# Performance work log

Hardware: AMD Instinct MI355X
Metric: run time of the kernel (lower is better)

The kernel has to match this reference:

```python
import jax, jax.numpy as jnp
from jax import lax
import numpy as np

D_MODEL = 2048
BATCH = 2
SEQ = 4096
DEPTH = 4
DEC_BATCH = 32
DEC_SEQ = 8
PAST_LEN = 16384

A_HEADS = 16
A_KV_HEADS = 2
A_GROUP = A_HEADS // A_KV_HEADS
A_HEAD_DIM = 64
A_WIDTH = A_HEADS * A_HEAD_DIM
A_KV_WIDTH = A_KV_HEADS * A_HEAD_DIM
WINDOW = 128
CHUNK = 128
B_GROUPS = 4
B_WIDTH = D_MODEL - A_WIDTH
B_GROUP_DIM = B_WIDTH // B_GROUPS
EVEN_IN = 2 * A_WIDTH + 2 * A_KV_WIDTH + 3 * B_WIDTH
EVEN_OUT = A_WIDTH + B_WIDTH
R_HEADS = 8
R_KEY_DIM = D_MODEL // R_HEADS
R_VAL_DIM = 2 * R_KEY_DIM
R_K_WIDTH = R_HEADS * R_KEY_DIM
R_V_WIDTH = R_HEADS * R_VAL_DIM
R_CHUNK = 128
RET_IN = 2 * R_K_WIDTH + 2 * R_V_WIDTH
MEM_LEN = 256
X_HEADS = 4
X_HEAD_DIM = 128
X_WIDTH = X_HEADS * X_HEAD_DIM

N_ATTN_LAYERS = (DEPTH + 1) // 2
N_RET_LAYERS = DEPTH // 2
EPS = 1e-6
NEG_INF = -1e30
F32 = jnp.float32


def rmsnorm(x, g):
    x32 = x.astype(F32)
    y = x32 * lax.rsqrt(jnp.mean(x32 * x32, axis=-1, keepdims=True) + EPS)
    return (y * g.astype(F32)).astype(x.dtype)


def standardize(x):
    x32 = x.astype(F32)
    xc = x32 - jnp.mean(x32, axis=-1, keepdims=True)
    return xc * lax.rsqrt(jnp.mean(xc * xc, axis=-1, keepdims=True) + EPS)


def alibi_slopes():
    return jnp.exp2(-8.0 * (jnp.arange(A_HEADS, dtype=F32) + 1.0) / A_HEADS)


def retention_log_decay():
    return jnp.log1p(-jnp.exp2(-5.0 - jnp.arange(R_HEADS, dtype=F32)))


def sink_window_attention(q, k, v, q_pos, k_pos, sinks):
    s = jnp.einsum('bnqkgd,bnskd->bnkgqs', q.astype(F32), k.astype(F32)) * (A_HEAD_DIM ** -0.5)
    dist = q_pos[:, :, None] - k_pos[:, None, :]
    valid = (dist >= 0) & (dist < WINDOW) & (k_pos[:, None, :] >= 0)
    slopes = alibi_slopes().reshape(A_KV_HEADS, A_GROUP)[None, None, :, :, None, None]
    s = jnp.where(valid[None, :, None, None], s - slopes * dist.astype(F32)[None, :, None, None], NEG_INF)
    sink = sinks.astype(F32).reshape(A_KV_HEADS, A_GROUP)[None, None, :, :, None, None]
    m = jnp.maximum(jnp.max(s, axis=-1, keepdims=True), sink)
    p = jnp.exp(s - m)
    denom = jnp.sum(p, axis=-1, keepdims=True) + jnp.exp(sink - m)
    return jnp.einsum('bnkgqs,bnskd->bnqkgd', p / denom, v.astype(F32))


def spatial_gate(u, v, w_s, b_s):
    tc = v.shape[2]
    causal = jnp.tril(jnp.ones((tc, tc), dtype=bool))
    ws = jnp.where(causal[None], w_s[:, :tc, :tc].astype(F32), 0.0)
    mixed = jnp.einsum('gij,bnjgc->bnigc', ws, v.astype(F32)) + b_s[:, :tc].astype(F32).T[:, :, None]
    return u.astype(F32) * mixed


def split_even(z):
    sizes = (A_WIDTH, A_KV_WIDTH, A_KV_WIDTH, A_WIDTH, B_WIDTH, B_WIDTH, B_WIDTH)
    idx = [int(i) for i in np.cumsum(sizes)[:-1]]
    return jnp.split(z, idx, axis=-1)


def even_output(x, a, ga, bo, gb, w_out):
    mixed = jnp.concatenate([jax.nn.silu(ga.astype(F32)) * a, jax.nn.silu(gb.astype(F32)) * bo], axis=-1)
    return x + mixed.astype(x.dtype) @ w_out


def shift_band(t):
    prev = jnp.concatenate([jnp.zeros_like(t[:, :1]), t[:, :-1]], axis=1)
    return jnp.concatenate([prev, t], axis=2)


def even_layer_prompt(x, g_mix, w_in, sinks, w_s, b_s, lnv_g, lnv_b, w_out):
    bsz, seq, _ = x.shape
    q, k, v, ga, u, vb, gb = split_even(rmsnorm(x, g_mix) @ w_in)
    nb = seq // WINDOW
    k = k.reshape(bsz, seq, A_KV_HEADS, A_HEAD_DIM)
    v = v.reshape(bsz, seq, A_KV_HEADS, A_HEAD_DIM)
    kb = shift_band(k.reshape(bsz, nb, WINDOW, A_KV_HEADS, A_HEAD_DIM))
    vbk = shift_band(v.reshape(bsz, nb, WINDOW, A_KV_HEADS, A_HEAD_DIM))
    pos = jnp.arange(seq, dtype=jnp.int32).reshape(nb, WINDOW)
    k_pos = jnp.concatenate([pos - WINDOW, pos], axis=1)
    qb = q.reshape(bsz, nb, WINDOW, A_KV_HEADS, A_GROUP, A_HEAD_DIM)
    a = sink_window_attention(qb, kb, vbk, pos, k_pos, sinks).reshape(bsz, seq, A_WIDTH)
    vn = standardize(vb) * lnv_g.astype(F32) + lnv_b.astype(F32)
    gshape = (bsz, seq // CHUNK, CHUNK, B_GROUPS, B_GROUP_DIM)
    bo = spatial_gate(u.reshape(gshape), vn.reshape(gshape), w_s, b_s).reshape(bsz, seq, B_WIDTH)
    return even_output(x, a, ga, bo, gb, w_out), k[:, -WINDOW:], v[:, -WINDOW:]


def even_layer_sample(x, win_k, win_v, g_mix, w_in, sinks, w_s, b_s, lnv_g, lnv_b, w_out):
    bsz, t, _ = x.shape
    q, k, v, ga, u, vb, gb = split_even(rmsnorm(x, g_mix) @ w_in)
    kk = jnp.concatenate([win_k.astype(x.dtype), k.reshape(bsz, t, A_KV_HEADS, A_HEAD_DIM)], axis=1)
    vv = jnp.concatenate([win_v.astype(x.dtype), v.reshape(bsz, t, A_KV_HEADS, A_HEAD_DIM)], axis=1)
    q_pos = (PAST_LEN + jnp.arange(t, dtype=jnp.int32))[None]
    k_pos = (PAST_LEN - WINDOW + jnp.arange(WINDOW + t, dtype=jnp.int32))[None]
    qb = q.reshape(bsz, 1, t, A_KV_HEADS, A_GROUP, A_HEAD_DIM)
    a = sink_window_attention(qb, kk[:, None], vv[:, None], q_pos, k_pos, sinks).reshape(bsz, t, A_WIDTH)
    vn = standardize(vb) * lnv_g.astype(F32) + lnv_b.astype(F32)
    gshape = (bsz, 1, t, B_GROUPS, B_GROUP_DIM)
    bo = spatial_gate(u.reshape(gshape), vn.reshape(gshape), w_s, b_s).reshape(bsz, t, B_WIDTH)
    y = even_output(x, a, ga, bo, gb, w_out)
    return y, kk[:, -WINDOW:], vv[:, -WINDOW:], vn.astype(x.dtype)


def retention_chunk(state, q, k, v, log_g):
    t = q.shape[1]
    i = jnp.arange(t, dtype=F32)
    rel = i[:, None] - i[None, :]
    decay = jnp.where(rel[None] >= 0, jnp.exp(jnp.maximum(rel, 0.0)[None] * log_g[:, None, None]), 0.0)
    scores = jnp.einsum('bthd,bshd->bhts', q, k) * decay[None]
    inner = jnp.einsum('bhts,bshe->bthe', scores, v)
    q_decay = jnp.exp((i[:, None] + 1.0) * log_g[None, :])
    cross = jnp.einsum('bthd,bhde->bthe', q * q_decay[None, :, :, None], state)
    k_decay = jnp.exp((t - 1.0 - i)[:, None] * log_g[None, :])
    new_state = jnp.exp(t * log_g)[None, :, None, None] * state + jnp.einsum('bshd,bshe->bhde', k * k_decay[None, :, :, None], v)
    return new_state, inner + cross


def split_ret(z, bsz, t):
    q, k, v, g = jnp.split(z, [R_K_WIDTH, 2 * R_K_WIDTH, 2 * R_K_WIDTH + R_V_WIDTH], axis=-1)
    q = q.reshape(bsz, t, R_HEADS, R_KEY_DIM).astype(F32)
    k = k.reshape(bsz, t, R_HEADS, R_KEY_DIM).astype(F32) * (R_KEY_DIM ** -0.5)
    v = v.reshape(bsz, t, R_HEADS, R_VAL_DIM).astype(F32)
    return q, k, v, g


def ret_output(x, o, g, w_out):
    bsz, t = x.shape[0], x.shape[1]
    on = standardize(o).reshape(bsz, t, R_V_WIDTH)
    return x + (jax.nn.silu(g.astype(F32)) * on).astype(x.dtype) @ w_out


def odd_layer_prompt(x, g_mix, w_in, w_out):
    bsz, seq, _ = x.shape
    q, k, v, g = split_ret(rmsnorm(x, g_mix) @ w_in, bsz, seq)
    log_g = retention_log_decay()
    nc = seq // R_CHUNK

    def to_chunks(a):
        return a.reshape(bsz, nc, R_CHUNK, a.shape[2], a.shape[3]).swapaxes(0, 1)

    def step(state, qkv):
        qc, kc, vc = qkv
        return retention_chunk(state, qc, kc, vc, log_g)

    state0 = jnp.zeros((bsz, R_HEADS, R_KEY_DIM, R_VAL_DIM), F32)
    state, o = lax.scan(step, state0, (to_chunks(q), to_chunks(k), to_chunks(v)))
    o = o.swapaxes(0, 1).reshape(bsz, seq, R_HEADS, R_VAL_DIM)
    return ret_output(x, o, g, w_out), state.astype(x.dtype)


def odd_layer_sample(x, state, g_mix, w_in, w_out):
    bsz, t, _ = x.shape
    q, k, v, g = split_ret(rmsnorm(x, g_mix) @ w_in, bsz, t)
    new_state, o = retention_chunk(state.astype(F32), q, k, v, retention_log_decay())
    return ret_output(x, o, g, w_out), new_state.astype(state.dtype)


def memory_kv(mem, g_mem, w_k, w_v):
    bsz, m, _ = mem.shape
    h = rmsnorm(mem, g_mem)
    return (h @ w_k).reshape(bsz, m, X_HEADS, X_HEAD_DIM), (h @ w_v).reshape(bsz, m, X_HEADS, X_HEAD_DIM)


def cross_attend(x, g, w_q, w_o, mem_k, mem_v):
    bsz, t, _ = x.shape
    q = (rmsnorm(x, g) @ w_q).reshape(bsz, t, X_HEADS, X_HEAD_DIM)
    s = jnp.einsum('bthd,bmhd->bhtm', q.astype(F32), mem_k.astype(F32)) * (X_HEAD_DIM ** -0.5)
    p = jax.nn.softmax(s, axis=-1)
    o = jnp.einsum('bhtm,bmhd->bthd', p, mem_v.astype(F32)).reshape(bsz, t, X_WIDTH)
    return x + o.astype(x.dtype) @ w_o


def setup_inputs(seed: int = 0) -> dict:
    key = jax.random.key(seed)
    ks = iter(jax.random.split(key, 32))

    def nrm(shape, scale):
        return scale * jax.random.normal(next(ks), shape, F32)

    na, nr = N_ATTN_LAYERS, N_RET_LAYERS
    return {
        'x_prompt': nrm((BATCH, SEQ, D_MODEL), 1.0),
        'x_sample': nrm((DEC_BATCH, DEC_SEQ, D_MODEL), 1.0),
        'cache_win_k': nrm((na, DEC_BATCH, WINDOW, A_KV_HEADS, A_HEAD_DIM), 1.0),
        'cache_win_v': nrm((na, DEC_BATCH, WINDOW, A_KV_HEADS, A_HEAD_DIM), 1.0),
        'state_ret': nrm((nr, DEC_BATCH, R_HEADS, R_KEY_DIM, R_VAL_DIM), 0.3),
        'cache_mem_k': nrm((DEPTH, DEC_BATCH, MEM_LEN, X_HEADS, X_HEAD_DIM), 1.0),
        'cache_mem_v': nrm((DEPTH, DEC_BATCH, MEM_LEN, X_HEADS, X_HEAD_DIM), 1.0),
        'mem_prompt': nrm((BATCH, MEM_LEN, D_MODEL), 1.0),
        'norm_mix': 1.0 + nrm((DEPTH, D_MODEL), 0.02),
        'w_in_even': nrm((na, D_MODEL, EVEN_IN), D_MODEL ** -0.5),
        'attn_sinks': nrm((na, A_HEADS), 1.0),
        'w_spatial': nrm((na, B_GROUPS, CHUNK, CHUNK), CHUNK ** -0.5),
        'b_spatial': 1.0 + nrm((na, B_GROUPS, CHUNK), 0.1),
        'norm_v_g': 1.0 + nrm((na, B_WIDTH), 0.02),
        'norm_v_b': nrm((na, B_WIDTH), 0.02),
        'w_out_even': nrm((na, EVEN_OUT, D_MODEL), EVEN_OUT ** -0.5),
        'w_in_ret': nrm((nr, D_MODEL, RET_IN), D_MODEL ** -0.5),
        'w_out_ret': nrm((nr, R_V_WIDTH, D_MODEL), R_V_WIDTH ** -0.5),
        'norm_cross': 1.0 + nrm((DEPTH, D_MODEL), 0.02),
        'norm_mem': 1.0 + nrm((DEPTH, D_MODEL), 0.02),
        'w_xq': nrm((DEPTH, D_MODEL, X_WIDTH), D_MODEL ** -0.5),
        'w_xk': nrm((DEPTH, D_MODEL, X_WIDTH), D_MODEL ** -0.5),
        'w_xv': nrm((DEPTH, D_MODEL, X_WIDTH), D_MODEL ** -0.5),
        'w_xo': nrm((DEPTH, X_WIDTH, D_MODEL), X_WIDTH ** -0.5),
        'norm_final': 1.0 + nrm((D_MODEL,), 0.02),
    }


def reference(x_prompt, x_sample, cache_win_k, cache_win_v, state_ret, cache_mem_k, cache_mem_v, mem_prompt,
              norm_mix, w_in_even, attn_sinks, w_spatial, b_spatial, norm_v_g, norm_v_b, w_out_even,
              w_in_ret, w_out_ret, norm_cross, norm_mem, w_xq, w_xk, w_xv, w_xo, norm_final):
    xp, xs = x_prompt, x_sample
    wkp, wvp, rsp, mkp, mvp = [], [], [], [], []
    wks, wvs, rss, cvs = [], [], [], []
# ... rest of the reference not shown
```

## Files before the change

kernel.hip:

```cpp
#include <hip/hip_runtime.h>
#include <hip/hip_cooperative_groups.h>
#include <cstdio>
#include <cstdint>
namespace cg = cooperative_groups;
namespace pg8 {
#define PG8_LAS __attribute__((address_space(3)))
typedef unsigned short bf16_t;
typedef short bf16x8 __attribute__((ext_vector_type(8)));
typedef float f32x4 __attribute__((ext_vector_type(4)));
typedef unsigned u32x4 __attribute__((ext_vector_type(4)));
constexpr int BM = 256, BK = 64, HALF = 128, HTB = HALF * BK * 2  , STAGE_BYTES = 8 * HTB, NXCD = 8, WGM = 8;

__host__ __device__ __forceinline__ int lds_byte(int r, int c) { const int st = (r >> 4) * 2 + (c >> 5), rr = r & 15, cc = c & 31, ob = rr * 64 + cc * 2; return st * 1024 + (ob ^ (((ob >> 9) & 1) << 5)); }
__host__ __device__ __forceinline__ void stage_rc(int b, int& R, int& C) { const int st = b / 1024, sb = b % 1024, swz = sb ^ (((sb >> 9) & 1) << 5); R = (st >> 1) * 16 + swz / 64; C = (st & 1) * 32 + (swz % 64) / 2; }
__host__ __device__ __forceinline__ int perm32(int rho) { const int n = rho >> 4, i = rho & 15; return 8 * (i >> 2) + 4 * n + (i & 3); }

struct Unit { int pm, pn; };
struct Gemm { const bf16_t* A; const bf16_t* Bt; int M, N, K, ld; };

struct StaticOrder {
    int nM, nN, nwg, G, c;
    __host__ __device__ void init(int M, int N, int G_, int c_) { nM = M / BM; nN = N / BM; nwg = nM * nN; G = G_; c = c_; }
    __host__ __device__ bool next(int i, Unit& u) const {
        const long L = (long)i * G + c; if (L >= nwg) return false;
// ... 550 lines not shown
        if (ks < nks) {
            const int j0 = 32 * ks + 8 * g;
            const float* wp = w_s + ((size_t)gr * 128 + i) * 128 + j0;
            const f32x4 a = *(const f32x4*)wp, c = *(const f32x4*)(wp + 4);
            w.x = pk2(j0 + 0 <= i ? a[0] : 0.f, j0 + 1 <= i ? a[1] : 0.f); w.y = pk2(j0 + 2 <= i ? a[2] : 0.f, j0 + 3 <= i ? a[3] : 0.f);
            w.z = pk2(j0 + 4 <= i ? c[0] : 0.f, j0 + 5 <= i ? c[1] : 0.f); w.w = pk2(j0 + 6 <= i ? c[2] : 0.f, j0 + 7 <= i ? c[3] : 0.f);
        }
        bfr[ks] = as_bf16x8(w);
    }
    const float bias = b_s[gr * 128 + i];
    const size_t tok = tok0 + i;
    u32x2 uq[16], gq[16];
#pragma unroll
    for (int ct = 0; ct < 16; ++ct) { const int col = gr * 256 + 16 * ct + 4 * g; uq[ct] = *(const u32x2*)(z + tok * EIN + 2304 + col); gq[ct] = *(const u32x2*)(z + tok * EIN + 4352 + col); }
#pragma unroll
    for (int ct = 0; ct < 16; ++ct) {
        f32x4 acc = {0.f, 0.f, 0.f, 0.f};
#pragma unroll
        for (int ks = 0; ks < 4; ++ks)
            if (ks < nks) {
                LAS unsigned char* ap = vn + (32 * ks + 8 * g + q4) * 528 + (16 * ct + 4 * p4) * 2;
                const bf16x8 a = tr_read8(ap, ap + 4 * 528);
                acc = MFMA16(a, bfr[ks], acc);
            }
        const int col = gr * 256 + 16 * ct + 4 * g;
        const u32x2 uw = uq[ct], gw = gq[ct];
        u32x2 w;
        w.x = pk2(bf_lo(gw.x) * bf_lo(uw.x) * (acc[0] + bias), bf_hi(gw.x) * bf_hi(uw.x) * (acc[1] + bias));
        w.y = pk2(bf_lo(gw.y) * bf_lo(uw.y) * (acc[2] + bias), bf_hi(gw.y) * bf_hi(uw.y) * (acc[3] + bias));
        *(u32x2*)(mix + tok * 2048 + 1024 + col) = w;
    }
    __syncthreads();
}

__device__ __forceinline__ void gate_sample_item(const bf16_t* z, bf16_t* mix, float* cvs  , const float* w_s, const float* b_s,
                                                 const float* lnv_g, const float* lnv_b, int it, int lane) {
    const int cq = it & 7, b = it >> 3, gr = cq >> 1;
    const size_t tok0 = (size_t)T_P + b * 8;
    const int c = cq * 128 + 2 * lane;
    float vn0[8], vn1[8];
#pragma unroll
    for (int j = 0; j < 8; ++j) {
        const bf16_t* vp = z + (tok0 + j) * EIN + 3328 + lane * 16;
        const u32x4 a = *(const u32x4*)vp, cc = *(const u32x4*)(vp + 8);
        float v[16] = {bf_lo(a.x), bf_hi(a.x), bf_lo(a.y), bf_hi(a.y), bf_lo(a.z), bf_hi(a.z), bf_lo(a.w), bf_hi(a.w),
                       bf_lo(cc.x), bf_hi(cc.x), bf_lo(cc.y), bf_hi(cc.y), bf_lo(cc.z), bf_hi(cc.z), bf_lo(cc.w), bf_hi(cc.w)};
        float s = 0.f;
#pragma unroll
        for (int e = 0; e < 16; ++e) s += v[e];
        const float mean = wave_sum(s) * (1.0f / 1024.0f);
        float q = 0.f;
#pragma unroll
        for (int e = 0; e < 16; ++e) { const float d = v[e] - mean; q += d * d; }
        const float rstd = rsqrtf(wave_sum(q) * (1.0f / 1024.0f) + EPSN);
        const unsigned xw = *(const unsigned*)(z + (tok0 + j) * EIN + 3328 + c);
        vn0[j] = (bf_lo(xw) - mean) * rstd * lnv_g[c] + lnv_b[c];
        vn1[j] = (bf_hi(xw) - mean) * rstd * lnv_g[c + 1] + lnv_b[c + 1];
        *(f32x2*)(cvs + ((size_t)b * 8 + j) * 1024 + c) = (f32x2){vn0[j], vn1[j]};
    }
#pragma unroll
    for (int t = 0; t < 8; ++t) {
        float m0 = b_s[gr * 128 + t], m1 = m0;
#pragma unroll
        for (int j = 0; j < 8; ++j)
            if (j <= t) { const float w = w_s[((size_t)gr * 128 + t) * 128 + j]; m0 += w * vn0[j]; m1 += w * vn1[j]; }
        const unsigned uw = *(const unsigned*)(z + (tok0 + t) * EIN + 2304 + c), gw = *(const unsigned*)(z + (tok0 + t) * EIN + 4352 + c);
        *(unsigned*)(mix + (tok0 + t) * 2048 + 1024 + c) = pk2(bf_lo(gw) * bf_lo(uw) * m0, bf_hi(gw) * bf_hi(uw) * m1);
    }
}

__device__ __forceinline__ void ret_prompt_item(LAS unsigned char* lds, const bf16_t* z, bf16_t* o, float* state_out, int item, int tid) {
    const int et = item & 7, h = (item >> 3) & 7, b = item >> 6;
    const int wave = tid >> 6, lane = tid & 63, l15 = lane & 15, g = lane >> 4, q4 = l15 >> 2, p4 = lane & 3;
    const float lg = log1pf(-exp2f(-5.0f - (float)h));
    LAS unsigned char* Kn = lds;
    LAS unsigned char* Vn = lds + 67584;
    LAS unsigned char* Vd = Vn + 18432;
    LAS unsigned char* St = Vd + 18432;
    for (int idx = tid; idx < 33792 / 4; idx += NTHREADS) ((LAS unsigned*)St)[idx] = 0u;
    f32x4 accS[4][2];
#pragma unroll
    for (int e4 = 0; e4 < 4; ++e4) { accS[e4][0] = (f32x4){0.f, 0.f, 0.f, 0.f}; accS[e4][1] = (f32x4){0.f, 0.f, 0.f, 0.f}; }
    const float g128 = expf(128.0f * lg);
    const int itw = (wave < 4) ? wave : 11 - wave;
    const int i = 16 * itw + l15;
    const float qd = expf((float)(i + 1) * lg);
    const float lg2 = lg * 1.44269504089f;
    u32x4 kreg[8], vreg[2];
    {
        const size_t tk = (size_t)b * SEQL;
#pragma unroll
        for (int r = 0; r < 8; ++r) { const int idx = tid + 512 * r, row = idx >> 5, ch = idx & 31; kreg[r] = *(const u32x4*)(z + (tk + row) * RIN + 2048 + h * 256 + ch * 8); }
#pragma unroll
        for (int r = 0; r < 2; ++r) { const int idx = tid + 512 * r, row = idx >> 3, ch = idx & 7; vreg[r] = *(const u32x4*)(z + (tk + row) * RIN + 4096 + h * 512 + et * 64 + ch * 8); }
    }
    for (int c = 0; c < 32; ++c) {
        const size_t tok0 = (size_t)b * SEQL + c * 128;
        bf16x8 qf[8];
#pragma unroll
        for (int ks = 0; ks < 8; ++ks) qf[ks] = *(const bf16x8*)(z + (tok0 + i) * RIN + h * 256 + 32 * ks + 8 * g);
        __syncthreads();
#pragma unroll
        for (int r = 0; r < 8; ++r) { const int idx = tid + 512 * r, row = idx >> 5, ch = idx & 31; *(LAS u32x4*)(Kn + row * 528 + ch * 16) = kreg[r]; }
#pragma unroll
        for (int r = 0; r < 2; ++r) {
            const int idx = tid + 512 * r, row = idx >> 3, ch = idx & 7;
            const u32x4 v = vreg[r];
            *(LAS u32x4*)(Vn + row * 144 + ch * 16) = v;
            const float dec = __builtin_amdgcn_exp2f((float)(127 - row) * lg2);
            u32x4 w; w.x = pk2(bf_lo(v.x) * dec, bf_hi(v.x) * dec); w.y = pk2(bf_lo(v.y) * dec, bf_hi(v.y) * dec);
            w.z = pk2(bf_lo(v.z) * dec, bf_hi(v.z) * dec); w.w = pk2(bf_lo(v.w) * dec, bf_hi(v.w) * dec);
            *(LAS u32x4*)(Vd + row * 144 + ch * 16) = w;
        }
        __syncthreads();
        if (c + 1 < 32) {
            const size_t tk = tok0 + 128;
#pragma unroll
            for (int r = 0; r < 8; ++r) { const int idx = tid + 512 * r, row = idx >> 5, ch = idx & 31; kreg[r] = *(const u32x4*)(z + (tk + row) * RIN + 2048 + h * 256 + ch * 8); }
#pragma unroll
            for (int r = 0; r < 2; ++r) { const int idx = tid + 512 * r, row = idx >> 3, ch = idx & 7; vreg[r] = *(const u32x4*)(z + (tk + row) * RIN + 4096 + h * 512 + et * 64 + ch * 8); }
        }
        f32x4 ao[4];
#pragma unroll
        for (int e4 = 0; e4 < 4; ++e4) {
            f32x4 a = {0.f, 0.f, 0.f, 0.f};
#pragma unroll
            for (int ks = 0; ks < 8; ++ks) { const bf16x8 sa = *(const LAS bf16x8*)(St + (16 * e4 + l15) * 528 + (32 * ks + 8 * g) * 2); a = MFMA16(sa, qf[ks], a); }
            ao[e4] = a * qd;
        }
#pragma unroll 1
        for (int u = 0; u < 4; ++u) {
            if (2 * u <= itw) {
                f32x4 p0 = {0.f, 0.f, 0.f, 0.f}, p1 = {0.f, 0.f, 0.f, 0.f};
#pragma unroll
                for (int ks = 0; ks < 8; ++ks) { const bf16x8 ka = *(const LAS bf16x8*)(Kn + (32 * u + l15) * 528 + (32 * ks + 8 * g) * 2); p0 = MFMA16(ka, qf[ks], p0); }
                if (2 * u + 1 <= itw) {
#pragma unroll
                    for (int ks = 0; ks < 8; ++ks) { const bf16x8 ka = *(const LAS bf16x8*)(Kn + (32 * u + 16 + l15) * 528 + (32 * ks + 8 * g) * 2); p1 = MFMA16(ka, qf[ks], p1); }
                }
                float d0[4], d1[4];
#pragma unroll
                for (int jj = 0; jj < 4; ++jj) {
                    const int j0 = 32 * u + 4 * g + jj, j1 = j0 + 16;
                    d0[jj] = (i >= j0) ? p0[jj] * __builtin_amdgcn_exp2f((float)(i - j0) * lg2) : 0.f;
                    d1[jj] = (i >= j1) ? p1[jj] * __builtin_amdgcn_exp2f((float)(i - j1) * lg2) : 0.f;
                }
                u32x4 pw; pw.x = pk2(d0[0], d0[1]); pw.y = pk2(d0[2], d0[3]); pw.z = pk2(d1[0], d1[1]); pw.w = pk2(d1[2], d1[3]);
                const bf16x8 pb = as_bf16x8(pw);
#pragma unroll
                for (int e4 = 0; e4 < 4; ++e4) {
                    LAS unsigned char* ap = Vn + (32 * u + 4 * g + q4) * 144 + (16 * e4 + 4 * p4) * 2;
                    const bf16x8 va = tr_read8(ap, ap + 16 * 144);
                    ao[e4] = MFMA16(va, pb, ao[e4]);
                }
            }
        }
#pragma unroll
        for (int e4 = 0; e4 < 4; ++e4) {
            u32x2 w; w.x = pk2(ao[e4][0], ao[e4][1]); w.y = pk2(ao[e4][2], ao[e4][3]);
            *(u32x2*)(o + (tok0 + i) * 4096 + h * 512 + et * 64 + 16 * e4 + 4 * g) = w;
        }
        __syncthreads();
#pragma unroll
        for (int e4 = 0; e4 < 4; ++e4) { accS[e4][0] = accS[e4][0] * g128; accS[e4][1] = accS[e4][1] * g128; }
#pragma unroll
        for (int ks = 0; ks < 4; ++ks) {
            bf16x8 kb[2];
#pragma unroll
            for (int dt = 0; dt < 2; ++dt) { LAS unsigned char* bp = Kn + (32 * ks + 8 * g + q4) * 528 + (16 * (2 * wave + dt) + 4 * p4) * 2; kb[dt] = tr_read8(bp, bp + 4 * 528); }
#pragma unroll
            for (int e4 = 0; e4 < 4; ++e4) {
                LAS unsigned char* ap = Vd + (32 * ks + 8 * g + q4) * 144 + (16 * e4 + 4 * p4) * 2;
                const bf16x8 va = tr_read8(ap, ap + 4 * 144);
                accS[e4][0] = MFMA16(kb[0], va, accS[e4][0]); accS[e4][1] = MFMA16(kb[1], va, accS[e4][1]);
            }
        }
#pragma unroll
        for (int e4 = 0; e4 < 4; ++e4)
#pragma unroll
            for (int dt = 0; dt < 2; ++dt)
            { u32x2 w; w.x = pk2(accS[e4][dt][0], accS[e4][dt][1]); w.y = pk2(accS[e4][dt][2], accS[e4][dt][3]);
                *(LAS u32x2*)(St + (16 * e4 + l15) * 528 + (16 * (2 * wave + dt) + 4 * g) * 2) = w; }
    }
#pragma unroll
    for (int e4 = 0; e4 < 4; ++e4)
#pragma unroll
        for (int dt = 0; dt < 2; ++dt) {
#pragma unroll
            for (int jj = 0; jj < 4; ++jj) { const int d = 16 * (2 * wave + dt) + 4 * g + jj;
                state_out[((size_t)(b * 8 + h) * 256 + d) * 512 + et * 64 + 16 * e4 + l15] = accS[e4][dt][jj]; }
        }
    __syncthreads();
}

__device__ __forceinline__ void ret_sample_item(LAS unsigned char* lds, const bf16_t* z, bf16_t* o, const float* S_in, float* S_out, int item, int tid) {
    const int h = item & 7, b = item >> 3;
    const float lg = log1pf(-exp2f(-5.0f - (float)h));
    LAS float* qs = (LAS float*)lds;
    LAS float* ks = qs + 2048;
    LAS float* scs = ks + 2048;
    LAS float* red = scs + 64;
    const size_t tok0 = (size_t)T_P + b * 8;
    {
        const int t = tid >> 6, ln = tid & 63;
        const u32x2 qw = *(const u32x2*)(z + (tok0 + t) * RIN + h * 256 + 4 * ln), kw = *(const u32x2*)(z + (tok0 + t) * RIN + 2048 + h * 256 + 4 * ln);
        qs[(4 * ln + 0) * 8 + t] = bf_lo(qw.x); qs[(4 * ln + 1) * 8 + t] = bf_hi(qw.x); qs[(4 * ln + 2) * 8 + t] = bf_lo(qw.y); qs[(4 * ln + 3) * 8 + t] = bf_hi(qw.y);
        ks[(4 * ln + 0) * 8 + t] = bf_lo(kw.x); ks[(4 * ln + 1) * 8 + t] = bf_hi(kw.x); ks[(4 * ln + 2) * 8 + t] = bf_lo(kw.y); ks[(4 * ln + 3) * 8 + t] = bf_hi(kw.y);
    }
    __syncthreads();
    if (tid < 64) {
        const int t = tid >> 3, s = tid & 7; float a = 0.f;
        for (int d = 0; d < 256; ++d) a += qs[d * 8 + t] * ks[d * 8 + s];
        scs[t * 8 + s] = (t >= s) ? a * expf((float)(t - s) * lg) : 0.f;
    }
    const int eg = tid & 127, dq = tid >> 7, e = 4 * eg;
    f32x4 vd[8], cr[8];
#pragma unroll
    for (int s = 0; s < 8; ++s) {
        const u32x2 vw = *(const u32x2*)(z + (tok0 + s) * RIN + 4096 + h * 512 + e);
// ... 392 lines not shown
#if defined(__HIP_DEVICE_COMPILE__)
#define ASSUME_GLOBAL(p) do { __builtin_assume(!__builtin_amdgcn_is_shared((const void*)(p))); __builtin_assume(!__builtin_amdgcn_is_private((const void*)(p))); } while (0)
#else
#define ASSUME_GLOBAL(p) do { } while (0)
#endif
#define INP(name, idx) const float* name; { int ii_ = (idx); asm volatile("" : "+s"(ii_)); { const GAS float* g_ = (const GAS float*)P.in[ii_]; asm volatile("" : "+s"(g_)); name = (const float*)g_; } }
#define WSB(name, type, off) type* name; { GAS unsigned char* w_ = (GAS unsigned char*)P.ws; OPQ64(w_); name = (type*)(w_ + (off)); }
#define OUTP(name) float* name; { GAS float* o_ = (GAS float*)P.out; OPQ64(o_); name = (float*)o_; }
#ifndef REPMASK
#define REPMASK 0
#endif
#define REP(k) ((((REPMASK) >> (k)) & 1) ? 2 : 1)
#ifndef PHMASK
#define PHMASK 0xFFFFFFFF
#endif
#define PHS(k) (((PHMASK) >> (k)) & 1)
#define PH(k) ((((PHMASK) >> (k)) & 1) && pc >= ph_lo && pc < ph_hi)
#define GRID_SYNC() do { if (pc >= ph_lo && pc + 1 < ph_hi) { GAS unsigned char* w_ = (GAS unsigned char*)P.ws; OPQ64(w_); XcdBarrier xb_; xb_.bar = (unsigned*)(w_ + WS_BAR); xb_.x = xb_xcc_id(); xb_.st = (volatile LAS unsigned*)(lds + LDS_BYTES - 16); xcd_barrier(xb_); } ++pc; } while (0)
#define RUN_GEMM(EPI, Aptr, Bptr, Mv, Nv, Kv, Eobj, coff) do { pg8::Gemm gg{(const pg8::bf16_t*)(Aptr), (const pg8::bf16_t*)(Bptr), (Mv), (Nv), (Kv), (Kv)}; \
        pg8::StaticOrder SO; SO.init((Mv), (Nv), G, (bid + (coff)) % G); pg8::gemm_phase<EPI, pg8::StaticOrder, true, true>(lds, gg, SO, (Eobj)); } while (0)

    for (int rep_ = 0; rep_ < (PH(0) ? REP(0) : 0); ++rep_) {
                PHASE_IDS
        INP(x_prompt, 0) INP(x_sample, 1) INP(mem_prompt, 7) INP(norm_mix, 8) INP(w_in_even, 9) INP(w_out_even, 15) INP(w_in_ret, 16) INP(w_out_ret, 17)
        INP(norm_cross, 18) INP(norm_mem, 19) INP(w_xq, 20) INP(w_xk, 21) INP(w_xv, 22) INP(w_xo, 23)
        WSB(WinE, bf16_t, WS_WINE) WSB(WoutE, bf16_t, WS_WOUTE) WSB(WinR, bf16_t, WS_WINR) WSB(WoutR, bf16_t, WS_WOUTR)
        WSB(Wxq, bf16_t, WS_WXQ) WSB(Wxo, bf16_t, WS_WXO) WSB(Wxkv, bf16_t, WS_WXKV)
        WSB(X, float, WS_X) WSB(XB, bf16_t, WS_XB) WSB(SS, float, WS_SS) WSB(MEMB, bf16_t, WS_MEMB) WSB(MEMSS, float, WS_MEMSS)
        LAS float* scr = (LAS float*)(lds + wave * 16384);
        constexpr int NITEMS = 2 * (5376 + 2048 + 12288 + 4096) + 4 * 2048;
        for (int it = gw; it < NITEMS; it += NGW) {
            int r = it;
#define SEG(cnt, ...) if (r < (cnt)) { p0_transpose_item(__VA_ARGS__); continue; } r -= (cnt);
            SEG(5376, w_in_even, 2048, EIN, WinE, 0, scr, r, lane, norm_mix, 0, 0, 1.f)
            SEG(5376, w_in_even + (size_t)2048 * EIN, 2048, EIN, WinE + (size_t)EIN * 2048, 0, scr, r, lane, norm_mix + 2 * 2048, 0, 0, 1.f)
            SEG(2048, w_out_even, 2048, 2048, WoutE, 0, scr, r, lane, nullptr, 0, 0, 1.f)
            SEG(2048, w_out_even + (size_t)2048 * 2048, 2048, 2048, WoutE + (size_t)2048 * 2048, 0, scr, r, lane, nullptr, 0, 0, 1.f)
            SEG(12288, w_in_ret, 2048, RIN, WinR, 0, scr, r, lane, norm_mix + 1 * 2048, 2048, 4096, 0.0625f)
            SEG(12288, w_in_ret + (size_t)2048 * RIN, 2048, RIN, WinR + (size_t)RIN * 2048, 0, scr, r, lane, norm_mix + 3 * 2048, 2048, 4096, 0.0625f)
            SEG(4096, w_out_ret, 4096, 2048, WoutR, 0, scr, r, lane, nullptr, 0, 0, 1.f)
            SEG(4096, w_out_ret + (size_t)4096 * 2048, 4096, 2048, WoutR + (size_t)2048 * 4096, 0, scr, r, lane, nullptr, 0, 0, 1.f)
            {
                const int l = r >> 11, q = (r >> 9) & 3, rr = r & 511;
                if (q == 0) p0_transpose_item(w_xq + (size_t)l * 2048 * 512, 2048, 512, Wxq + (size_t)l * 512 * 2048, 0, scr, rr, lane, norm_cross + l * 2048, 0, 0, 1.f);
                else if (q == 1) p0_transpose_item(w_xo + (size_t)l * 512 * 2048, 512, 2048, Wxo + (size_t)l * 2048 * 512, 0, scr, rr, lane, nullptr, 0, 0, 1.f);
                else if (q == 2) p0_transpose_item(w_xk + (size_t)l * 2048 * 512, 2048, 512, Wxkv, l * 1024, scr, rr, lane, norm_mem + l * 2048, 0, 0, 1.f);
                else p0_transpose_item(w_xv + (size_t)l * 2048 * 512, 2048, 512, Wxkv, l * 1024 + 512, scr, rr, lane, norm_mem + l * 2048, 0, 0, 1.f);
            }
#undef SEG
        }
        for (int m = gw; m < T_ALL + 512; m += NGW) {
            if (m < T_P) p0_row(x_prompt + (size_t)m * 2048, nullptr, XB + (size_t)m * 2048, SS + (size_t)m * 32, lane);
            else if (m < T_ALL) p0_row(x_sample + (size_t)(m - T_P) * 2048, nullptr, XB + (size_t)m * 2048, SS + (size_t)m * 32, lane);
            else { const int mm = m - T_ALL; p0_row(mem_prompt + (size_t)mm * 2048, nullptr, MEMB + (size_t)mm * 2048, MEMSS + (size_t)mm * 32, lane); }
        }
    }
    GRID_SYNC();

#pragma unroll 1
    for (int l = 0; l < 4; ++l) {
        const int li = l >> 1;
        if ((l & 1) == 0) {
            for (int rep_ = 0; rep_ < (PH(1) ? REP(1) : 0); ++rep_) {
                PHASE_IDS
                WSB(Z, bf16_t, WS_Z) WSB(SS, float, WS_SS) WSB(VT, bf16_t, WS_VT) WSB(XB, bf16_t, WS_XB) WSB(WinE, bf16_t, WS_WINE)
                pg8::EpiZ E{Z, EIN, SS, 5, 9, 17, 21, 4, VT, T_ALL};
                RUN_GEMM(pg8::EpiZ, XB, WinE + (size_t)li * EIN * 2048, T_ALL, EIN, 2048, E, 0);
            }
            if (PH(1) && l == 0) {
                PHASE_IDS
                WSB(MEMKV, bf16_t, WS_MEMKV) WSB(MEMVT, bf16_t, WS_MEMVT) WSB(MEMSS, float, WS_MEMSS) WSB(MEMB, bf16_t, WS_MEMB) WSB(Wxkv, bf16_t, WS_WXKV) OUTP(out)
                pg8::EpiMem EM{MEMKV, MEMVT, out + OUT_MKP, out + OUT_MVP, MEMSS};
                RUN_GEMM(pg8::EpiMem, MEMB, Wxkv, 512, 4096, 2048, EM, G - (33 * 21) % G);
            }
            GRID_SYNC();
            for (int rep_ = 0; rep_ < (PH(2) ? REP(2) : 0); ++rep_) {
                PHASE_IDS
                INP(cache_win_k, 2) INP(cache_win_v, 3) INP(attn_sinks, 10) INP(w_spatial, 11) INP(b_spatial, 12) INP(norm_v_g, 13) INP(norm_v_b, 14) OUTP(out)
                WSB(Z, bf16_t, WS_Z) WSB(MIX, bf16_t, WS_MIX) WSB(VT, bf16_t, WS_VT)
                const float* sinks = attn_sinks + li * 16;
                const float* w_s = w_spatial + (size_t)li * 4 * 128 * 128; const float* b_s = b_spatial + li * 4 * 128;
                const float* lg_ = norm_v_g + li * 1024; const float* lb_ = norm_v_b + li * 1024;
                const float* ck = cache_win_k + (size_t)li * 32 * 128 * 128; const float* cv = cache_win_v + (size_t)li * 32 * 128 * 128;
                if (PHS(12)) for (int blk = bid; blk < 256; blk += G) { const int item = (G == 256) ? ((((blk & 7) * 8 + (blk >> 5)) << 2) | ((blk >> 3) & 3)) : blk;
                    gate_prompt_item(lds, Z, MIX, w_s, b_s, lg_, lb_, item, tid); }
                if (PHS(13)) {
                    if (NGW == 2048) {
                        if ((gw & 3) == 0) attn_prompt_item(Z, VT, MIX, sinks, 7680 + (gw >> 2), lane);
                        else { const int hw = (gw >> 2) * 3 + (gw & 3) - 1; for (int j = 0; j < 5; ++j) attn_prompt_item(Z, VT, MIX, sinks, j * 1536 + hw, lane); }
                    } else for (int it = gw; it < 8192; it += NGW) attn_prompt_item(Z, VT, MIX, sinks, it, lane);
                }
                LAS float* wl = (LAS float*)(lds + wave * 12288);
                if (PHS(14)) for (int it = gw; it < 2048; it += NGW) if ((it & 3) == 0) attn_sample_item(wl, Z, MIX, sinks, ck, cv, it >> 2, lane);
                if (PHS(15)) for (int it = gw; it < 2048; it += NGW) if ((it & 7) == 4) gate_sample_item(Z, MIX, out + OUT_CVS + (size_t)li * 262144, w_s, b_s, lg_, lb_, it >> 3, lane);
                const int gt = bid * NTHREADS + tid, NGT = G * NTHREADS;
                for (int idx = gt; idx < 32768; idx += NGT) {
                    const int c = idx & 127, j = (idx >> 7) & 127, b = idx >> 14;
                    const size_t tk = (size_t)b * SEQL + 3968 + j;
                    out[OUT_WKP + (size_t)li * 32768 + idx] = bf1(Z[tk * EIN + 1024 + c]);
                    out[OUT_WVP + (size_t)li * 32768 + idx] = bf1(Z[tk * EIN + 1152 + c]);
                }
                for (int idx = gt; idx < 524288; idx += NGT) {
                    const int c = idx & 127, j = (idx >> 7) & 127, b = idx >> 14;
                    float kvv, vvv;
                    if (j < 120) { kvv = ck[((size_t)b * 128 + j + 8) * 128 + c]; vvv = cv[((size_t)b * 128 + j + 8) * 128 + c]; }
                    else { const size_t tk = (size_t)T_P + b * 8 + (j - 120); kvv = bf1(Z[tk * EIN + 1024 + c]); vvv = bf1(Z[tk * EIN + 1152 + c]); }
                    out[OUT_WKS + (size_t)li * 524288 + idx] = kvv;
                    out[OUT_WVS + (size_t)li * 524288 + idx] = vvv;
                }
            }
            GRID_SYNC();
            if (PH(3)) {
                PHASE_IDS
                WSB(X, float, WS_X) WSB(XB, bf16_t, WS_XB) WSB(SS, float, WS_SS) WSB(MIX, bf16_t, WS_MIX) WSB(WoutE, bf16_t, WS_WOUTE)
                pg8::EpiRes E{XB, SS};
                for (int blk = bid; blk < 256; blk += G) sample_out_block(lds, MIX, WoutE + (size_t)li * 2048 * 2048, 2048, XB, SS, blk, tid);
                RUN_GEMM(pg8::EpiRes, MIX, WoutE + (size_t)li * 2048 * 2048, T_P, 2048, 2048, E, 0);
            }
            GRID_SYNC();
        } else {
            for (int rep_ = 0; rep_ < (PH(4) ? REP(4) : 0); ++rep_) {
                PHASE_IDS
                WSB(Z, bf16_t, WS_Z) WSB(SS, float, WS_SS) WSB(VT, bf16_t, WS_VT) WSB(XB, bf16_t, WS_XB) WSB(WinR, bf16_t, WS_WINR)
                pg8::EpiZ E{Z, RIN, SS, 32, 48, 0, 0, -1, VT, T_ALL};
                RUN_GEMM(pg8::EpiZ, XB, WinR + (size_t)li * RIN * 2048, T_P, RIN, 2048, E, 0);
            }
            GRID_SYNC();
            for (int rep_ = 0; rep_ < (PH(5) ? REP(5) : 0); ++rep_) {
                PHASE_IDS
                INP(state_ret, 4) OUTP(out) WSB(Z, bf16_t, WS_Z) WSB(OB, bf16_t, WS_O)
                const int half = G / 2;
                if (bid < half) {
                    if (PHS(16)) for (int blk = bid; blk < 128; blk += half) { const int item = (half == 128) ? ((((blk & 7) * 2 + (blk >> 6)) << 3) | ((blk >> 3) & 7)) : blk;
                        ret_prompt_item(lds, Z, OB, out + OUT_RSP + (size_t)li * 2097152, item, tid); }
                } else {
                    {
                        WSB(XBs, bf16_t, WS_XB) WSB(SSs, float, WS_SS) WSB(WinRs, bf16_t, WS_WINR) WSB(VTs, bf16_t, WS_VT) WSB(CNT, unsigned, WS_BAR)
                        pg8::EpiZ Es{Z + (size_t)T_P * RIN, RIN, SSs + (size_t)T_P * 32, 32, 48, 0, 0, -1, VTs, T_ALL};
                        pg8::Gemm gs{(const pg8::bf16_t*)(XBs + (size_t)T_P * 2048), (const pg8::bf16_t*)(WinRs + (size_t)li * RIN * 2048), 256, RIN, 2048, 2048};
                        pg8::StaticOrder SOs; SOs.init(256, RIN, G - half, bid - half); pg8::gemm_phase<pg8::EpiZ, pg8::StaticOrder, true, true>(lds, gs, SOs, Es);
                        unsigned* cw = CNT + 3600 + 64 * li;
                        const bool has_unit = (bid - half) < 48;
                        if (has_unit) { asm volatile("s_waitcnt vmcnt(0)" ::: "memory"); __builtin_amdgcn_fence(__ATOMIC_RELEASE, "agent"); asm volatile("s_waitcnt vmcnt(0)" ::: "memory"); }
                        __syncthreads();
                        if (tid == 0) {
                            if (has_unit) __hip_atomic_fetch_add(cw, 1u, __ATOMIC_RELAXED, __HIP_MEMORY_SCOPE_AGENT);
                            unsigned spins = 0;
                            while (__hip_atomic_load(cw, __ATOMIC_RELAXED, __HIP_MEMORY_SCOPE_AGENT) < 48u) { __builtin_amdgcn_s_sleep(8); if (++spins > (1u << 22)) break; }
                            __builtin_amdgcn_fence(__ATOMIC_ACQUIRE, "agent"); asm volatile("s_waitcnt vmcnt(0)" ::: "memory");
                        }
                        __syncthreads();
                    }
                    if (PHS(17)) for (int item = bid - half; item < 256; item += (G - half))
                        ret_sample_item(lds, Z, OB, state_ret + (size_t)li * 33554432, out + OUT_RSS + (size_t)li * 33554432, item, tid);
                }
            }
            GRID_SYNC();
            for (int rep_ = 0; rep_ < (PH(6) ? REP(6) : 0); ++rep_) {
                PHASE_IDS
                WSB(Z, bf16_t, WS_Z) WSB(OB, bf16_t, WS_O) WSB(MIX, bf16_t, WS_MIX)
                for (int it0 = gw; it0 < T_ALL * 8; it0 += 4 * NGW) {
                    u32x4 av[4], gv[4];
#pragma unroll
                    for (int r = 0; r < 4; ++r) {
                        int it = it0 + r * NGW; it = it < T_ALL * 8 ? it : gw;
                        const int h = it & 7; const size_t tok = it >> 3;
                        av[r] = *(const u32x4*)(OB + tok * 4096 + h * 512 + 8 * lane); gv[r] = *(const u32x4*)(Z + tok * RIN + 8192 + h * 512 + 8 * lane);
                    }
#pragma unroll
                    for (int r = 0; r < 4; ++r) {
                        const int it = it0 + r * NGW;
                        const int h = it & 7; const size_t tok = it >> 3;
                        const u32x4 a = av[r], gq = gv[r];
                        float v[8] = {bf_lo(a.x), bf_hi(a.x), bf_lo(a.y), bf_hi(a.y), bf_lo(a.z), bf_hi(a.z), bf_lo(a.w), bf_hi(a.w)};
                        float s = 0.f;
#pragma unroll
                        for (int e = 0; e < 8; ++e) s += v[e];
                        const float mean = wave_sum(s) * (1.0f / 512.0f);
                        float q = 0.f;
#pragma unroll
                        for (int e = 0; e < 8; ++e) { v[e] -= mean; q += v[e] * v[e]; }
                        const float rstd = rsqrtf(wave_sum(q) * (1.0f / 512.0f) + EPSN);
                        u32x4 w; w.x = pk2(v[0] * rstd * bf_lo(gq.x), v[1] * rstd * bf_hi(gq.x)); w.y = pk2(v[2] * rstd * bf_lo(gq.y), v[3] * rstd * bf_hi(gq.y));
                        w.z = pk2(v[4] * rstd * bf_lo(gq.z), v[5] * rstd * bf_hi(gq.z)); w.w = pk2(v[6] * rstd * bf_lo(gq.w), v[7] * rstd * bf_hi(gq.w));
                        if (it < T_ALL * 8) *(u32x4*)(MIX + tok * 4096 + h * 512 + 8 * lane) = w;
                    }
                }
            }
            GRID_SYNC();
            if (PH(7)) {
                PHASE_IDS
// ... 86 lines not shown
```

Measured before the change: 3.325 ms.

## Vectorize window cache copies, drop wave remap and gate item swizzle

The copy loops that write the prompt and sample sliding-window K/V outputs now move 8 elements per thread with 128-bit loads and stores instead of one scalar element each. This cuts instruction count and widens memory transactions in that copy phase. Separately, the retention prompt kernel drops the wave-to-row remap that paired light and heavy causal waves, and the gated-MLP prompt items drop their block-to-item swizzle. Both are unrelated scheduling reversals that may bring back load imbalance or poorer locality.

```diff
diff --git a/kernel.hip b/kernel.hip
--- a/kernel.hip
+++ b/kernel.hip
@@ -656,8 +656,7 @@
 #pragma unroll
     for (int e4 = 0; e4 < 4; ++e4) { accS[e4][0] = (f32x4){0.f, 0.f, 0.f, 0.f}; accS[e4][1] = (f32x4){0.f, 0.f, 0.f, 0.f}; }
     const float g128 = expf(128.0f * lg);
-    const int itw = (wave < 4) ? wave : 11 - wave;
-    const int i = 16 * itw + l15;
+    const int i = 16 * wave + l15;
     const float qd = expf((float)(i + 1) * lg);
     const float lg2 = lg * 1.44269504089f;
     u32x4 kreg[8], vreg[2];
@@ -704,11 +703,11 @@
         }
 #pragma unroll 1
         for (int u = 0; u < 4; ++u) {
-            if (2 * u <= itw) {
+            if (2 * u <= wave) {
                 f32x4 p0 = {0.f, 0.f, 0.f, 0.f}, p1 = {0.f, 0.f, 0.f, 0.f};
 #pragma unroll
                 for (int ks = 0; ks < 8; ++ks) { const bf16x8 ka = *(const LAS bf16x8*)(Kn + (32 * u + l15) * 528 + (32 * ks + 8 * g) * 2); p0 = MFMA16(ka, qf[ks], p0); }
-                if (2 * u + 1 <= itw) {
+                if (2 * u + 1 <= wave) {
 #pragma unroll
                     for (int ks = 0; ks < 8; ++ks) { const bf16x8 ka = *(const LAS bf16x8*)(Kn + (32 * u + 16 + l15) * 528 + (32 * ks + 8 * g) * 2); p1 = MFMA16(ka, qf[ks], p1); }
                 }
@@ -1267,8 +1266,7 @@
                 const float* w_s = w_spatial + (size_t)li * 4 * 128 * 128; const float* b_s = b_spatial + li * 4 * 128;
                 const float* lg_ = norm_v_g + li * 1024; const float* lb_ = norm_v_b + li * 1024;
                 const float* ck = cache_win_k + (size_t)li * 32 * 128 * 128; const float* cv = cache_win_v + (size_t)li * 32 * 128 * 128;
-                if (PHS(12)) for (int blk = bid; blk < 256; blk += G) { const int item = (G == 256) ? ((((blk & 7) * 8 + (blk >> 5)) << 2) | ((blk >> 3) & 3)) : blk;
-                    gate_prompt_item(lds, Z, MIX, w_s, b_s, lg_, lb_, item, tid); }
+                if (PHS(12)) for (int item = bid; item < 256; item += G) gate_prompt_item(lds, Z, MIX, w_s, b_s, lg_, lb_, item, tid);
                 if (PHS(13)) {
                     if (NGW == 2048) {
                         if ((gw & 3) == 0) attn_prompt_item(Z, VT, MIX, sinks, 7680 + (gw >> 2), lane);
@@ -1279,19 +1277,27 @@
                 if (PHS(14)) for (int it = gw; it < 2048; it += NGW) if ((it & 3) == 0) attn_sample_item(wl, Z, MIX, sinks, ck, cv, it >> 2, lane);
                 if (PHS(15)) for (int it = gw; it < 2048; it += NGW) if ((it & 7) == 4) gate_sample_item(Z, MIX, out + OUT_CVS + (size_t)li * 262144, w_s, b_s, lg_, lb_, it >> 3, lane);
                 const int gt = bid * NTHREADS + tid, NGT = G * NTHREADS;
-                for (int idx = gt; idx < 32768; idx += NGT) {
-                    const int c = idx & 127, j = (idx >> 7) & 127, b = idx >> 14;
+                for (int idx = gt; idx < 4096; idx += NGT) {
+                    const int c8 = idx & 15, j = (idx >> 4) & 127, b = idx >> 11;
                     const size_t tk = (size_t)b * SEQL + 3968 + j;
-                    out[OUT_WKP + (size_t)li * 32768 + idx] = bf1(Z[tk * EIN + 1024 + c]);
-                    out[OUT_WVP + (size_t)li * 32768 + idx] = bf1(Z[tk * EIN + 1152 + c]);
+                    const u32x4 kw = *(const u32x4*)(Z + tk * EIN + 1024 + 8 * c8), vw = *(const u32x4*)(Z + tk * EIN + 1152 + 8 * c8);
+                    float* ko = out + OUT_WKP + (size_t)li * 32768 + (size_t)idx * 8; float* vo = out + OUT_WVP + (size_t)li * 32768 + (size_t)idx * 8;
+                    *(f32x4*)ko = (f32x4){bf_lo(kw.x), bf_hi(kw.x), bf_lo(kw.y), bf_hi(kw.y)}; *(f32x4*)(ko + 4) = (f32x4){bf_lo(kw.z), bf_hi(kw.z), bf_lo(kw.w), bf_hi(kw.w)};
+                    *(f32x4*)vo = (f32x4){bf_lo(vw.x), bf_hi(vw.x), bf_lo(vw.y), bf_hi(vw.y)}; *(f32x4*)(vo + 4) = (f32x4){bf_lo(vw.z), bf_hi(vw.z), bf_lo(vw.w), bf_hi(vw.w)};
                 }
-                for (int idx = gt; idx < 524288; idx += NGT) {
-                    const int c = idx & 127, j = (idx >> 7) & 127, b = idx >> 14;
-                    float kvv, vvv;
-                    if (j < 120) { kvv = ck[((size_t)b * 128 + j + 8) * 128 + c]; vvv = cv[((size_t)b * 128 + j + 8) * 128 + c]; }
-                    else { const size_t tk = (size_t)T_P + b * 8 + (j - 120); kvv = bf1(Z[tk * EIN + 1024 + c]); vvv = bf1(Z[tk * EIN + 1152 + c]); }
-                    out[OUT_WKS + (size_t)li * 524288 + idx] = kvv;
-                    out[OUT_WVS + (size_t)li * 524288 + idx] = vvv;
+                for (int idx = gt; idx < 65536; idx += NGT) {
+                    const int c8 = idx & 15, j = (idx >> 4) & 127, b = idx >> 11;
+                    float* ko = out + OUT_WKS + (size_t)li * 524288 + (size_t)idx * 8; float* vo = out + OUT_WVS + (size_t)li * 524288 + (size_t)idx * 8;
+                    if (j < 120) {
+                        const float* kp = ck + ((size_t)b * 128 + j + 8) * 128 + 8 * c8; const float* vp = cv + ((size_t)b * 128 + j + 8) * 128 + 8 * c8;
+                        const f32x4 k0 = *(const f32x4*)kp, k1 = *(const f32x4*)(kp + 4), v0 = *(const f32x4*)vp, v1 = *(const f32x4*)(vp + 4);
+                        *(f32x4*)ko = k0; *(f32x4*)(ko + 4) = k1; *(f32x4*)vo = v0; *(f32x4*)(vo + 4) = v1;
+                    } else {
+                        const size_t tk = (size_t)T_P + b * 8 + (j - 120);
+                        const u32x4 kw = *(const u32x4*)(Z + tk * EIN + 1024 + 8 * c8), vw = *(const u32x4*)(Z + tk * EIN + 1152 + 8 * c8);
+                        *(f32x4*)ko = (f32x4){bf_lo(kw.x), bf_hi(kw.x), bf_lo(kw.y), bf_hi(kw.y)}; *(f32x4*)(ko + 4) = (f32x4){bf_lo(kw.z), bf_hi(kw.z), bf_lo(kw.w), bf_hi(kw.w)};
+                        *(f32x4*)vo = (f32x4){bf_lo(vw.x), bf_hi(vw.x), bf_lo(vw.y), bf_hi(vw.y)}; *(f32x4*)(vo + 4) = (f32x4){bf_lo(vw.z), bf_hi(vw.z), bf_lo(vw.w), bf_hi(vw.w)};
+                    }
                 }
             }
             GRID_SYNC();
```

Measured after the change: 3.310 ms. No clear change (-0.4%).
